# Performance work log

Measured on AMD Instinct MI355X. Metric: run time of the kernel, lower is better.

## Reference

```python
import math
import jax, jax.numpy as jnp
from jax import lax
import numpy as np

D_MODEL = 1024
BATCH = 8
SEQ = 4096
DEPTH = 2
DEC_BATCH = 8
DEC_SEQ = 64

CHUNK = 64
N_META = 16
EPS = 1e-6
F32 = jnp.float32

SSD_HEADS = 8
SSD_HEAD_DIM = 64
SSD_INNER = SSD_HEADS * SSD_HEAD_DIM
SSD_GROUPS = 2
SSD_STATE = 128
SSD_CONV = 4
SSD_CONV_DIM = SSD_INNER + 2 * SSD_GROUPS * SSD_STATE
SSD_IN = SSD_INNER + SSD_CONV_DIM + SSD_HEADS

RW_HEADS = 8
RW_HEAD_DIM = 64
RW_DIM = RW_HEADS * RW_HEAD_DIM
RW_DECAY_LORA = 64
RW_A_LORA = 64
RW_GATE_LORA = 128
RW_IN = 3 * RW_DIM + RW_DECAY_LORA + RW_A_LORA + RW_GATE_LORA
RW_GN_EPS = 64e-5

HG_HEADS = 4
HG_KEY = 128
HG_VAL = 128
HG_KDIM = HG_HEADS * HG_KEY
HG_VDIM = HG_HEADS * HG_VAL
HG_IN = 2 * HG_KDIM + 2 * HG_VDIM

D_MIX = SSD_INNER + RW_DIM + HG_VDIM
N_IN = SSD_IN + RW_IN + HG_IN
D_FF = -(-8 * D_MODEL // (3 * 256)) * 256
EXP_CLAMP = 60.0


def _split(a, sizes):
    return jnp.split(a, np.cumsum(sizes)[:-1].tolist(), axis=-1)


def _rmsnorm(x, w):
    xf = x.astype(F32)
    y = xf * lax.rsqrt(jnp.mean(jnp.square(xf), -1, keepdims=True) + EPS)
    return (y * w.astype(F32)).astype(x.dtype)


def _group_rmsnorm(x, w, n_groups):
    shp = x.shape
    xf = x.astype(F32).reshape(shp[:-1] + (n_groups, shp[-1] // n_groups))
    y = xf * lax.rsqrt(jnp.mean(jnp.square(xf), -1, keepdims=True) + EPS)
    return y.reshape(shp) * w.astype(F32)


def _group_layernorm(x, w, b, n_groups, eps):
    shp = x.shape
    xf = x.astype(F32).reshape(shp[:-1] + (n_groups, shp[-1] // n_groups))
    mu = jnp.mean(xf, -1, keepdims=True)
    var = jnp.mean(jnp.square(xf - mu), -1, keepdims=True)
    y = (xf - mu) * lax.rsqrt(var + eps)
    return y.reshape(shp) * w.astype(F32) + b.astype(F32)


def _masked_exp(diff, mask):
    return jnp.where(mask, jnp.exp(jnp.where(mask, diff, 0.0)), 0.0)


def _causal_conv(u, buf, w, b):
    up = jnp.concatenate([buf.astype(u.dtype), u], axis=1)
    T = u.shape[1]
    y = sum(up[:, j:j + T] * w[j] for j in range(SSD_CONV)) + b
    return jax.nn.silu(y), up[:, -(SSD_CONV - 1):]


def _token_shift(u, prev, mu):
    shifted = jnp.concatenate([prev[:, None].astype(u.dtype), u[:, :-1]], axis=1)
    return u + (shifted - u) * mu, u[:, -1]


def _ssd_chunk_scan(x, loga, Bm, Cm, h0, chunk):
    b, T = x.shape[:2]
    n = T // chunk
    R = SSD_HEADS // SSD_GROUPS
    mask = jnp.tril(jnp.ones((chunk, chunk), bool))[None, :, :, None, None]

    def blocks(a):
        return jnp.moveaxis(a.astype(F32).reshape((b, n, chunk) + a.shape[2:]), 1, 0)

    def step(h, inp):
        xc, ac, bc, cc = inp
        xg = xc.reshape(b, chunk, SSD_GROUPS, R, SSD_HEAD_DIM)
        cum = jnp.cumsum(ac, axis=1).reshape(b, chunk, SSD_GROUPS, R)
        L = _masked_exp(cum[:, :, None] - cum[:, None], mask)
        cb = jnp.einsum('bign,bjgn->bijg', cc, bc)
        y = jnp.einsum('bijgr,bjgrp->bigrp', L * cb[..., None], xg)
        y = y + jnp.einsum('bign,bgrpn->bigrp', cc, h) * jnp.exp(cum)[..., None]
        h = h * jnp.exp(cum[:, -1])[..., None, None] + jnp.einsum(
            'bjgrp,bjgn->bgrpn', xg * jnp.exp(cum[:, -1:] - cum)[..., None], bc)
        return h, y

    hg0 = h0.astype(F32).reshape(b, SSD_GROUPS, R, SSD_HEAD_DIM, SSD_STATE)
    hT, ys = lax.scan(step, hg0, (blocks(x), blocks(loga), blocks(Bm), blocks(Cm)))
    y = jnp.moveaxis(ys, 0, 1).reshape(b, T, SSD_HEADS, SSD_HEAD_DIM)
    return y, hT.reshape(b, SSD_HEADS, SSD_HEAD_DIM, SSD_STATE)


def _gla_chunk_scan(q, k, v, logf, S0, chunk):
    b, T, H, K = q.shape
    n = T // chunk
    mask = jnp.tril(jnp.ones((chunk, chunk), bool))[None, :, :, None, None]

    def blocks(a):
        return jnp.moveaxis(a.astype(F32).reshape((b, n, chunk) + a.shape[2:]), 1, 0)

    def step(S, inp):
        qc, kc, vc, fc = inp
        cum = jnp.cumsum(fc, axis=1)
        dec = _masked_exp(cum[:, :, None] - cum[:, None], mask)
        A = jnp.einsum('bijhk,bjhk->bijh', dec * qc[:, :, None], kc)
        o = jnp.einsum('bijh,bjhv->bihv', A, vc) + jnp.einsum('bihk,bhkv->bihv', qc * jnp.exp(cum), S)
        S = S * jnp.exp(cum[:, -1])[..., None] + jnp.einsum(
            'bjhk,bjhv->bhkv', kc * jnp.exp(cum[:, -1:] - cum), vc)
        return S, o

    ST, os_ = lax.scan(step, S0.astype(F32), tuple(blocks(a) for a in (q, k, v, logf)))
    return jnp.moveaxis(os_, 0, 1).reshape(b, T, H, v.shape[-1]), ST


def _rwkv7_scan(r, w, k, v, a, bb, S0):
    def step(S, inp):
        rt, wt, kt, vt, at, bt = inp
        sa = jnp.einsum('bhvk,bhk->bhv', S, at)
        S = S * wt[:, :, None, :] + sa[..., None] * bt[:, :, None, :] + vt[..., None] * kt[:, :, None, :]
        return S, jnp.einsum('bhvk,bhk->bhv', S, rt)

    xs = tuple(jnp.moveaxis(t.astype(F32), 1, 0) for t in (r, w, k, v, a, bb))
    ST, outs = lax.scan(step, S0.astype(F32), xs)
    return jnp.moveaxis(outs, 0, 1), ST


def _run_segments(scan_fn, arrays, state, segs):
    outs, start = [], 0
    for length, chunk in segs:
        y, state = scan_fn(*[a[:, start:start + length] for a in arrays], state, chunk)
        outs.append(y)
        start += length
    return jnp.concatenate(outs, axis=1), state


def _lower_bounds(logits):
    s = jax.nn.softmax(logits.astype(F32), axis=0)
    return jnp.cumsum(s, axis=0) - s[0]


def _mixer(h, l, ssm0, conv0, rw0, shift0, hg0, segs, p):
    b, T, _ = h.shape
    proj = jnp.einsum('btd,dn->btn', h, p['w_in'][l])
    z, xbc, dt_raw, rw_in, hg_in = _split(proj, [SSD_INNER, SSD_CONV_DIM, SSD_HEADS, RW_IN, HG_IN])

    xbc, conv_new = _causal_conv(xbc, conv0, p['conv_w'][l], p['conv_b'][l])
    xs, Bm, Cm = _split(xbc.astype(F32), [SSD_INNER, SSD_GROUPS * SSD_STATE, SSD_GROUPS * SSD_STATE])
    dt = jax.nn.softplus(dt_raw.astype(F32) + p['dt_bias'][l])
    loga = -jnp.exp(p['a_log'][l].astype(F32)) * dt
    xh = xs.reshape(b, T, SSD_HEADS, SSD_HEAD_DIM)
    y_ssd, ssm_new = _run_segments(
        _ssd_chunk_scan,
        (xh * dt[..., None], loga, Bm.reshape(b, T, SSD_GROUPS, SSD_STATE), Cm.reshape(b, T, SSD_GROUPS, SSD_STATE)),
        ssm0, segs)
    y_ssd = (y_ssd + p['d_skip'][l][:, None] * xh).reshape(b, T, SSD_INNER)
    y_ssd = _group_rmsnorm(y_ssd * jax.nn.silu(z.astype(F32)), p['ssd_norm_w'][l], SSD_GROUPS)

    rw_in, shift_new = _token_shift(rw_in, shift0, p['rw_mu'][l])
    r, k, v, xw, xa, xg = _split(rw_in.astype(F32), [RW_DIM] * 3 + [RW_DECAY_LORA, RW_A_LORA, RW_GATE_LORA])
    logw = -jax.nn.softplus(-(p['rw_w0'][l] + jnp.tanh(xw) @ p['rw_w2'][l])) - 0.5
    decay = jnp.exp(-jnp.exp(logw))
    a = jax.nn.sigmoid(p['rw_a0'][l] + xa @ p['rw_a2'][l])
    g = jax.nn.sigmoid(xg) @ p['rw_g2'][l]
    heads = lambda t: t.reshape(b, T, RW_HEADS, RW_HEAD_DIM)
    kk = heads(k * p['rw_kk'][l])
    kk = kk * lax.rsqrt(jnp.sum(kk * kk, -1, keepdims=True) + 1e-12)
    k = k * (1.0 + (a - 1.0) * p['rw_ka'][l])
    rh, kh, vh, ah = heads(r), heads(k), heads(v), heads(a)
    o_rw, rw_new = _rwkv7_scan(rh, heads(decay), kh, vh, -kk, kk * ah, rw0)
    o_rw = _group_layernorm(o_rw.reshape(b, T, RW_DIM), p['rw_lnx_w'][l], p['rw_lnx_b'][l], RW_HEADS, RW_GN_EPS)
    bonus = jnp.sum(rh * kh * p['rw_rk'][l].reshape(RW_HEADS, RW_HEAD_DIM), -1, keepdims=True) * vh
    y_rw = (o_rw + bonus.reshape(b, T, RW_DIM)) * g

    q, fz, inp, gg = _split(hg_in.astype(F32), [HG_KDIM, HG_KDIM, HG_VDIM, HG_VDIM])
    lb = _lower_bounds(p['hg_lb_logits'])[l]
    logf = jax.nn.log_sigmoid(fz) + jnp.log1p(lb * jnp.exp(jnp.minimum(-fz, EXP_CLAMP)))
    kg = (1.0 - lb) * jax.nn.sigmoid(-fz)
    hk = lambda t: t.reshape(b, T, HG_HEADS, HG_KEY)
    o_hg, hg_new = _run_segments(
        _gla_chunk_scan, (hk(q), hk(kg), inp.reshape(b, T, HG_HEADS, HG_VAL), hk(logf)), hg0, segs)
    y_hg = _group_rmsnorm(o_hg.reshape(b, T, HG_VDIM), p['hg_norm_w'][l], HG_HEADS) * jax.nn.silu(gg)

    y = jnp.concatenate([y_ssd, y_rw, y_hg], axis=-1).astype(h.dtype)
    out = jnp.einsum('btm,md->btd', y, p['w_out'][l])
    dt_ = h.dtype
    return out, (ssm_new.astype(dt_), conv_new.astype(dt_), rw_new.astype(dt_),
                 shift_new.astype(dt_), hg_new.astype(dt_))


def _swiglu(h, wg, wu, wd):
    return (jax.nn.silu(h @ wg) * (h @ wu)) @ wd


def _trunk(x, states, segs, p):
    new = [[] for _ in range(5)]
    for l in range(DEPTH):
        st = [s[l] for s in states]
        m, ns = _mixer(_rmsnorm(x, p['norm1_w'][l]), l, *st, segs, p)
        x = x + m
        x = x + _swiglu(_rmsnorm(x, p['norm2_w'][l]), p['w_gate'][l], p['w_up'][l], p['w_down'][l])
        for lst, s in zip(new, ns):
            lst.append(s)
    return _rmsnorm(x, p['final_norm_w']), [jnp.stack(lst) for lst in new]


def setup_inputs(seed: int = 0) -> dict:
    k = jax.random.split(jax.random.key(seed), 40)

    def nrm(i, shape, scale):
        return jax.random.normal(k[i], shape, jnp.float32) * scale

    L = DEPTH
    dt0 = jnp.exp(jax.random.uniform(k[12], (L, SSD_HEADS), jnp.float32, math.log(1e-3), math.log(1e-1)))
    return {
        'x_prompt': nrm(0, (BATCH, SEQ, D_MODEL), 1.0),
        'x_sample': nrm(1, (DEC_BATCH, DEC_SEQ, D_MODEL), 1.0),
        'state_ssm': nrm(2, (L, DEC_BATCH, SSD_HEADS, SSD_HEAD_DIM, SSD_STATE), 0.1),
        'state_conv': nrm(3, (L, DEC_BATCH, SSD_CONV - 1, SSD_CONV_DIM), 1.0),
        'state_rwkv': nrm(4, (L, DEC_BATCH, RW_HEADS, RW_HEAD_DIM, RW_HEAD_DIM), 0.1),
        'state_shift': nrm(5, (L, DEC_BATCH, RW_IN), 1.0),
# ... rest of the reference not shown
```

## Files before the change

### kernel.hip

```cpp
#include <hip/hip_runtime.h>
#include <hip/hip_bf16.h>
#include <hip/hip_cooperative_groups.h>
#include <cstdio>
namespace cg = cooperative_groups;

#ifndef MEGA
#define MEGA 1
#endif

typedef unsigned short u16;
using bf16x8 = __attribute__((ext_vector_type(8))) short;
using f32x16 = __attribute__((ext_vector_type(16))) float;
using f32x4v = __attribute__((ext_vector_type(4))) float;

constexpr int DM = 1024;
constexpr int M_TOT = 33408;
constexpr int M_PROMPT = 32896;
constexpr int T_P = 4112;
constexpr int LDP = 5376;
constexpr int N_IN = 5384;
constexpr int D_FF = 2816;
constexpr int NBLK16 = M_TOT / 16;
constexpr int C_Z = 0, C_R = 512, C_GG = 1024, C_XBC = 1536, C_K = 2560, C_V = 3072, C_XW = 3584, C_XA = 3648,
              C_XG = 3712, C_Q = 3840, C_F = 4352, C_I = 4864;
// ... 14 lines not shown
  unsigned* bar;
};

__device__ __forceinline__ u16 f2bf(float f) {
  unsigned u = __float_as_uint(f);
  u += 0x7fffu + ((u >> 16) & 1u);
  return (u16)(u >> 16);
}
__device__ __forceinline__ float bf2f(u16 h) { return __uint_as_float(((unsigned)h) << 16); }
__device__ __forceinline__ float frcp_(float x) { return __builtin_amdgcn_rcpf(x); }
__device__ __forceinline__ float sigmoidf_(float x) { return frcp_(1.f + __expf(-x)); }
__device__ __forceinline__ float siluf_(float x) { return x * frcp_(1.f + __expf(-x)); }
__device__ __forceinline__ float softplusf_(float x) { return x > 20.f ? x : log1pf(__expf(x)); }

template <int CTRL>
__device__ __forceinline__ float dppf(float v) {
  return __int_as_float(__builtin_amdgcn_update_dpp(0, __float_as_int(v), CTRL, 0xF, 0xF, true));
}
__device__ __forceinline__ float sum16(float v) {
  v += dppf<0xB1>(v);
  v += dppf<0x4E>(v);
  v += dppf<0x141>(v);
  v += dppf<0x140>(v);
  return v;
}
__device__ __forceinline__ void sum16x2(float& a, float& b) {
  a += dppf<0xB1>(a); b += dppf<0xB1>(b);
  a += dppf<0x4E>(a); b += dppf<0x4E>(b);
  a += dppf<0x141>(a); b += dppf<0x141>(b);
  a += dppf<0x140>(a); b += dppf<0x140>(b);
}

__device__ __forceinline__ float sum8(float v) {
  v += dppf<0xB1>(v);
  v += dppf<0x4E>(v);
  v += dppf<0x141>(v);
  return v;
}
__device__ __forceinline__ void unpack8(const uint4& r, float* f) {
  f[0] = __uint_as_float(r.x << 16); f[1] = __uint_as_float(r.x & 0xffff0000u);
  f[2] = __uint_as_float(r.y << 16); f[3] = __uint_as_float(r.y & 0xffff0000u);
  f[4] = __uint_as_float(r.z << 16); f[5] = __uint_as_float(r.z & 0xffff0000u);
  f[6] = __uint_as_float(r.w << 16); f[7] = __uint_as_float(r.w & 0xffff0000u);
}
__device__ __forceinline__ uint4 pack8(const float* f) {
  uint4 r;
  r.x = f2bf(f[0]) | ((unsigned)f2bf(f[1]) << 16);
  r.y = f2bf(f[2]) | ((unsigned)f2bf(f[3]) << 16);
  r.z = f2bf(f[4]) | ((unsigned)f2bf(f[5]) << 16);
  r.w = f2bf(f[6]) | ((unsigned)f2bf(f[7]) << 16);
  return r;
}
__device__ __forceinline__ void ld8(const float* p, float* f) {
  float4 a = *(const float4*)p, b = *(const float4*)(p + 4);
  f[0] = a.x; f[1] = a.y; f[2] = a.z; f[3] = a.w; f[4] = b.x; f[5] = b.y; f[6] = b.z; f[7] = b.w;
}

struct F8 { float v[8]; };
__device__ __forceinline__ F8 up8(const uint4& r) { F8 f; unpack8(r, f.v); return f; }
__device__ __forceinline__ F8 ldf8(const float* p) { F8 f; ld8(p, f.v); return f; }
__device__ __forceinline__ F8 zero8() { F8 f; for (int e = 0; e < 8; ++e) f.v[e] = 0.f; return f; }
__device__ __forceinline__ float sum64(float v) {
  v = sum16(v);
  v += __shfl_xor(v, 16);
  v += __shfl_xor(v, 32);
  return v;
}

#define NOPK(x) asm("" : "+v"(x))
__device__ __forceinline__ int opaque_tid() {
  int t = threadIdx.x;
  asm volatile("" : "+v"(t));
  return t;
}
__device__ __forceinline__ int opaque_s(int v) {
  asm volatile("" : "+s"(v));
  return v;
}
#define BID opaque_s((int)blockIdx.x)
#define NBLK opaque_s((int)gridDim.x)
__device__ __forceinline__ int seq_base(int s) { return s < 8 ? s * T_P : M_PROMPT + (s - 8) * 64; }
__device__ __forceinline__ int seq_len(int s) { return s < 8 ? T_P : 64; }

__device__ __forceinline__ void phase_embed(const Params& p) {
  const long n4 = (long)M_TOT * 256;
  for (long idx = (long)BID * 256 + threadIdx.x, st_ = (long)NBLK * 256; idx < n4; idx += st_) {
    int m = (int)(idx >> 8), c4 = ((int)idx & 255) * 4;
    const float* src;
    if (m < M_PROMPT) {
      int b = m / T_P, t = m - b * T_P;
      src = (t < 16) ? p.meta + (long)t * DM : p.x_prompt + ((long)b * 4096 + (t - 16)) * DM;
    } else {
      src = p.x_sample + (long)(m - M_PROMPT) * DM;
    }
    float4 v = *(const float4*)(src + c4);
    ushort4 o;
    o.x = f2bf(v.x); o.y = f2bf(v.y); o.z = f2bf(v.z); o.w = f2bf(v.w);
    *(ushort4*)(p.XB + (long)m * DM + c4) = o;
  }
}

template <bool HAS_SCALE>
__device__ __forceinline__ void conv_tile(const float* __restrict__ src, int ldsrc, int srccol0, const float* __restrict__ scale,
                          u16* __restrict__ dst, int K, int k0, int n0, float* tile  ) {
  const int tid = opaque_tid();
  __syncthreads();
  {
    int nn = tid & 63, kb = tid >> 6;
#pragma unroll
    for (int i = 0; i < 16; ++i) {
      int kk = kb + 4 * i;
      float v = src[(long)(k0 + kk) * ldsrc + srccol0 + nn];
      if (HAS_SCALE) v *= scale[k0 + kk];
      tile[kk * 65 + nn] = v;
    }
  }
  __syncthreads();
  {
    int nn = tid >> 2, kq = (tid & 3) * 16;
    u16* d = dst + (long)(n0 + nn) * K + k0 + kq;
#pragma unroll
    for (int j = 0; j < 16; j += 2) {
      unsigned w = f2bf(tile[(kq + j) * 65 + nn]) | ((unsigned)f2bf(tile[(kq + j + 1) * 65 + nn]) << 16);
      *(unsigned*)(d + j) = w;
    }
  }
}

__device__ __forceinline__ int w1_srccol(int n0) {
  if (n0 < 512) return n0;
  if (n0 < 1024) return n0 - 512 + 1544;
  if (n0 < 1536) return n0 - 1024 + 4872;
  if (n0 < 2560) return n0 - 1536 + 512;
  if (n0 < 3840) return n0 - 2560 + 2056;
  return n0 - 3840 + 3336;
}

constexpr int CV_W1 = 16 * 84, CV_WO = 24 * 16, CV_WGU = 16 * 88, CV_WD = 44 * 16;
constexpr int CV_LORA = 32;
constexpr int CV_TOTAL = CV_W1 + CV_WO + CV_WGU + CV_WD + CV_LORA;

__device__ __forceinline__ void phase_convert(const Params& p, int l, float* smem) {
  for (int u = BID, nb_ = NBLK; u < CV_TOTAL; u += nb_) {
    if (u < CV_W1) {
      int kt = u % 16, nt = u / 16;
      conv_tile<true>(p.w_in + (long)l * DM * N_IN, N_IN, w1_srccol(nt * 64), p.norm1_w + l * DM, (p.WB + OFF_W1T), 1024, kt * 64,
                nt * 64, smem);
    } else if (u < CV_W1 + CV_WO) {
      int v = u - CV_W1;
      int kt = v % 24, nt = v / 24;
      conv_tile<false>(p.w_out + (long)l * 1536 * DM, DM, nt * 64, nullptr, (p.WB + OFF_WOT), 1536, kt * 64, nt * 64, smem);
    } else if (u < CV_W1 + CV_WO + CV_WGU) {
      int v = u - CV_W1 - CV_WO;
      int kt = v % 16, nt = v / 16;
      const float* wg = p.w_gate + (long)l * DM * D_FF;
      const float* wu = p.w_up + (long)l * DM * D_FF;
      const float* sc = p.norm2_w + l * DM;
      const int tid = opaque_tid();
      __syncthreads();
      {
        int nn = tid & 63, kb = tid >> 6;
        const float* src = (nn < 32) ? wg : wu;
        int col = nt * 32 + (nn & 31);
#pragma unroll
        for (int i = 0; i < 16; ++i) {
          int kk = kb + 4 * i;
          smem[kk * 65 + nn] = src[(long)(kt * 64 + kk) * D_FF + col] * sc[kt * 64 + kk];
        }
      }
      __syncthreads();
      {
        int nn = tid >> 2, kq = (tid & 3) * 16;
        u16* d = (p.WB + OFF_WGU) + (long)(nt * 64 + nn) * 1024 + kt * 64 + kq;
#pragma unroll
        for (int j = 0; j < 16; j += 2) {
          unsigned w = f2bf(smem[(kq + j) * 65 + nn]) | ((unsigned)f2bf(smem[(kq + j + 1) * 65 + nn]) << 16);
          *(unsigned*)(d + j) = w;
        }
      }
    } else if (u >= CV_W1 + CV_WO + CV_WGU + CV_WD) {
      int v = u - (CV_W1 + CV_WO + CV_WGU + CV_WD);
      const int tid = opaque_tid();
#pragma unroll 4
      for (int i = 0; i < 16; ++i) {
        int e = v * 4096 + i * 256 + tid;
        if (e < 32768) {
          int n = e >> 6, k = e & 63;
          (p.WB + OFF_W2T)[e] = f2bf(p.rw_w2[(long)l * 64 * 512 + k * 512 + n]);
        } else if (e < 65536) {
          int e2 = e - 32768, n = e2 >> 6, k = e2 & 63;
          (p.WB + OFF_A2T)[e2] = f2bf(p.rw_a2[(long)l * 64 * 512 + k * 512 + n]);
        } else {
          int e2 = e - 65536, n = e2 >> 7, k = e2 & 127;
          (p.WB + OFF_G2T)[e2] = f2bf(p.rw_g2[(long)l * 128 * 512 + k * 512 + n]);
        }
      }
    } else {
      int v = u - CV_W1 - CV_WO - CV_WGU;
      int kt = v % 44, nt = v / 44;
      conv_tile<false>(p.w_down + (long)l * D_FF * DM, DM, nt * 64, nullptr, (p.WB + OFF_WDT), D_FF, kt * 64, nt * 64, smem);
    }
  }
}

template <bool WITH_DT>
__device__ __forceinline__ void phase_rowstat(const Params& p, int l, float* smem) {
  const int tid = opaque_tid(), lane = tid & 63, wid = tid >> 6;
  float* dtw = smem;
  if (WITH_DT) {
    __syncthreads();
    const float* w = p.w_in + (long)l * DM * N_IN + 1536;
    const float* nw = p.norm1_w + l * DM;
    for (int i = tid; i < 8192; i += 256) {
      int k = i >> 3, h = i & 7;
      dtw[i] = w[(long)k * N_IN + h] * nw[k];
    }
    __syncthreads();
  }
  for (int blk = BID, nb_ = NBLK; blk < NBLK16; blk += nb_) {
    for (int rr = wid; rr < 16; rr += 4) {
      int m = blk * 16 + rr;
      float ss = 0.f;
      float d[8];
#pragma unroll
      for (int h = 0; h < 8; ++h) d[h] = 0.f;
#pragma unroll 1
      for (int j = 0; j < 4; ++j) {
        int k0 = lane * 4 + 256 * j;
        uint2 raw = *(const uint2*)(p.XB + (long)m * DM + k0);
        float xs[4] = {bf2f((u16)(raw.x & 0xffff)), bf2f((u16)(raw.x >> 16)), bf2f((u16)(raw.y & 0xffff)),
                       bf2f((u16)(raw.y >> 16))};
#pragma unroll
        for (int e = 0; e < 4; ++e) {
          float x = xs[e];
          ss += x * x;
          if (WITH_DT) {
            float4 w0 = *(const float4*)(dtw + (k0 + e) * 8);
            float4 w1 = *(const float4*)(dtw + (k0 + e) * 8 + 4);
            d[0] += x * w0.x; d[1] += x * w0.y; d[2] += x * w0.z; d[3] += x * w0.w;
            d[4] += x * w1.x; d[5] += x * w1.y; d[6] += x * w1.z; d[7] += x * w1.w;
          }
        }
      }
      ss = sum64(ss);
      float rs = rsqrtf(ss * (1.f / 1024.f) + 1e-6f);
      if (WITH_DT) {
#pragma unroll
        for (int h = 0; h < 8; ++h) d[h] = sum64(d[h]);
        if (lane == 0) {
#pragma unroll
          for (int h = 0; h < 8; ++h) (p.FB + FOFF_DTRAW)[(long)m * 8 + h] = d[h] * rs;
        }
      }
      if (lane == 0) (p.FB + FOFF_RS)[m] = rs;
    }
  }
}

constexpr int G_BK = 32, G_LDS_ROW = 80;
constexpr int G_OPER_BYTES = 128 * G_LDS_ROW;
template <int MODE>
__device__ __forceinline__ void phase_gemm(const Params& p, const u16* __restrict__ A, int lda, const u16* __restrict__ Bt, int K,
                           int nN, char* smem) {
  const int tid = opaque_tid(), lane = tid & 63, wid = tid >> 6, wm = wid >> 1, wn = wid & 1;
  const int nM = M_TOT / 128;
  const int ntiles = nM * nN;
  const int nk = K / G_BK;
  const int lrow = tid >> 2, lkc = tid & 3;
  for (int tile = BID, nb_ = NBLK; tile < ntiles; tile += nb_) {
    constexpr int GM = 32;
    int grp = tile / (GM * nN);
    int first_m = grp * GM;
    int gsz = min(GM, nM - first_m);
    int rem = tile - grp * GM * nN;
    int pm = first_m + rem % gsz, pn = rem / gsz;
    const u16* gA = A + (long)(pm * 128 + lrow) * lda + lkc * 8;
    const u16* gB = Bt + (long)(pn * 128 + lrow) * K + lkc * 8;
    f32x16 acc[2][2];
#pragma unroll
    for (int i = 0; i < 2; ++i)
#pragma unroll
      for (int j = 0; j < 2; ++j)
#pragma unroll
        for (int r = 0; r < 16; ++r) acc[i][j][r] = 0.f;
    uint4 xa0, xa1, xb0, xb1, ya0, ya1, yb0, yb1, za0, za1, zb0, zb1;
#define G_LOAD(S, KT)                                                  \
  {                                                                    \
    S##a0 = *(const uint4*)(gA + (KT) * G_BK);                         \
    S##a1 = *(const uint4*)(gA + (long)64 * lda + (KT) * G_BK);        \
    S##b0 = *(const uint4*)(gB + (KT) * G_BK);                         \
    S##b1 = *(const uint4*)(gB + (long)64 * K + (KT) * G_BK);          \
  }
#define G_STORE(S, BUF)                                                \
  {                                                                    \
    char* dA = smem + (BUF) * 2 * G_OPER_BYTES;                        \
    char* dB = dA + G_OPER_BYTES;                                      \
    *(uint4*)(dA + lrow * G_LDS_ROW + lkc * 16) = S##a0;               \
    *(uint4*)(dA + (lrow + 64) * G_LDS_ROW + lkc * 16) = S##a1;        \
    *(uint4*)(dB + lrow * G_LDS_ROW + lkc * 16) = S##b0;               \
    *(uint4*)(dB + (lrow + 64) * G_LDS_ROW + lkc * 16) = S##b1;        \
  }
#define G_COMPUTE(BUF)                                                                           \
  {                                                                                              \
    const char* sA = smem + (BUF) * 2 * G_OPER_BYTES;                                            \
    const char* sB = sA + G_OPER_BYTES;                                                          \
    _Pragma("unroll") for (int ks = 0; ks < 2; ++ks) {                                           \
      bf16x8 af[2], bfr[2];                                                                      \
      const int koff = (ks * 16 + (lane >> 5) * 8) * 2;                                          \
      _Pragma("unroll") for (int i = 0; i < 2; ++i)                                              \
        af[i] = *(const bf16x8*)(sA + (wm * 64 + i * 32 + (lane & 31)) * G_LDS_ROW + koff);      \
      _Pragma("unroll") for (int j = 0; j < 2; ++j)                                              \
        bfr[j] = *(const bf16x8*)(sB + (wn * 64 + j * 32 + (lane & 31)) * G_LDS_ROW + koff);     \
      __builtin_amdgcn_s_setprio(1);                                                             \
      _Pragma("unroll") for (int i = 0; i < 2; ++i)                                              \
        _Pragma("unroll") for (int j = 0; j < 2; ++j)                                            \
          acc[i][j] = __builtin_amdgcn_mfma_f32_32x32x16_bf16(af[i], bfr[j], acc[i][j], 0, 0, 0); \
      __builtin_amdgcn_s_setprio(0);                                                             \
    }                                                                                            \
  }
    G_LOAD(x, 0);
    G_LOAD(y, 1);
    G_LOAD(z, 2);
    __builtin_amdgcn_sched_barrier(0);
    __syncthreads();
    G_STORE(x, 0);
    __syncthreads();
#define G_STEP(T, SNEXT, SFREE, BUF)                          \
    if ((T) < nk) {                                           \
      if ((T) + 1 < nk) G_STORE(SNEXT, (BUF) ^ 1);            \
      if ((T) + 3 < nk) G_LOAD(SFREE, (T) + 3);               \
      __builtin_amdgcn_sched_barrier(0);                      \
      G_COMPUTE(BUF);                                         \
      __builtin_amdgcn_sched_barrier(0);                      \
      __syncthreads();                                        \
    }
    for (int kt = 0; kt < nk; kt += 6) {
      G_STEP(kt + 0, y, x, 0);
      G_STEP(kt + 1, z, y, 1);
      G_STEP(kt + 2, x, z, 0);
      G_STEP(kt + 3, y, x, 1);
      G_STEP(kt + 4, z, y, 0);
      G_STEP(kt + 5, x, z, 1);
    }
#undef G_STEP
#undef G_LOAD
#undef G_STORE
#undef G_COMPUTE
    const int colb = pn * 128 + wn * 64 + (lane & 31);
    const int rowb = pm * 128 + wm * 64 + 4 * (lane >> 5);
    if (MODE == 1) {
#pragma unroll
      for (int i = 0; i < 2; ++i)
#pragma unroll
        for (int r = 0; r < 16; ++r) {
          int row = rowb + i * 32 + (r & 3) + 8 * (r >> 2);
          float rs = (p.FB + FOFF_RS)[row];
#pragma unroll
          for (int j = 0; j < 2; ++j) {
            int col = colb + j * 32;
            u16 v = f2bf(acc[i][j][r] * rs);
            p.PROJ[(long)row * LDP + col] = v;
            if ((row & 15) == 15) {
              int jj = -1;
              if (col >= C_R && col < C_GG) jj = col - C_R;
              else if (col >= C_K && col < C_Q) jj = col - C_K + 512;
              if (jj >= 0) p.BND[(long)(row >> 4) * 1792 + jj] = v;
            }
            if ((row & 15) >= 13 && col >= C_XBC + 512 && col < C_XBC + 1024)
              p.BND2[((long)(row >> 4) * 3 + ((row & 15) - 13)) * 512 + (col - (C_XBC + 512))] = v;
          }
        }
    } else if (MODE == 2) {
#pragma unroll
      for (int i = 0; i < 2; ++i)
#pragma unroll
        for (int r = 0; r < 16; ++r) {
          int row = rowb + i * 32 + (r & 3) + 8 * (r >> 2);
#pragma unroll
          for (int j = 0; j < 2; ++j) {
            int col = colb + j * 32;
            u16* px = p.XB + (long)row * DM + col;
            *px = f2bf(bf2f(*px) + acc[i][j][r]);
          }
        }
    } else {
      const int cact = pn * 64 + wn * 32 + (lane & 31);
      u16* ACT = p.PROJ;
#pragma unroll
      for (int i = 0; i < 2; ++i)
#pragma unroll
        for (int r = 0; r < 16; ++r) {
          int row = rowb + i * 32 + (r & 3) + 8 * (r >> 2);
          float rs = (p.FB + FOFF_RS)[row];
          float g = acc[i][0][r] * rs, u = acc[i][1][r] * rs;
          ACT[(long)row * D_FF + cact] = f2bf(siluf_(g) * u);
        }
    }
  }
}

__device__ __forceinline__ void phase_pre(const Params& p, int l, float* smem) {
  u16* XWb = (u16*)smem;
  u16* XAb = (u16*)smem + 16 * 72;
  constexpr int LDW = 260;
  float* AW = smem + 1152;
  float* AA = smem + 1152 + 16 * LDW;
  const float* mu = p.rw_mu + l * 1792;
  for (int blk = BID, nb_ = NBLK; blk < NBLK16; blk += nb_) {
    const int tid = opaque_tid(), lane = tid & 63, wid = tid >> 6;
    const int T = tid >> 4, Q = tid & 15;
    const int m0 = blk * 16;
    const long m = m0 + T;
    int s, t0;
    if (m0 < M_PROMPT) { s = m0 / T_P; t0 = m0 - s * T_P; } else { s = 8 + (m0 - M_PROMPT) / 64; t0 = (m0 - M_PROMPT) & 63; }
    const bool first = (t0 == 0);
    u16* row = p.PROJ + m * LDP;
    const u16* bndrow = p.BND + (long)(blk > 0 ? blk - 1 : 0) * 1792;
    const float* shrow = p.state_shift + ((long)l * 8 + (s >= 8 ? s - 8 : 0)) * 1792;
    const bool seqstart = first && (T == 0);
#define SHIFT8(DST, J, COL)                                                                 \
    {                                                                                       \
      float cur_[8], pv_[8], mj_[8];                                                        \
      unpack8(*(const uint4*)(row + (COL)), cur_);                                          \
      const u16* ps_ = (T > 0) ? (row - LDP + (COL)) : (bndrow + (J));                      \
      unpack8(*(const uint4*)ps_, pv_);                                                     \
      if (seqstart) {                                                                       \
        if (s >= 8) ld8(shrow + (J), pv_);                                                  \
        else { _Pragma("unroll") for (int e = 0; e < 8; ++e) pv_[e] = 0.f; }                \
      }                                                                                     \
      ld8(mu + (J), mj_);                                                                   \
      _Pragma("unroll") for (int e = 0; e < 8; ++e) DST[e] = cur_[e] + (pv_[e] - cur_[e]) * mj_[e]; \
    }
    __syncthreads();
    {
      float sh0[8], sh1[8];
      SHIFT8(sh0, 1536 + Q * 8, C_XW + Q * 8);
      SHIFT8(sh1, 1664 + Q * 8, C_XG + Q * 8);
      __syncthreads();
      if (Q < 8) {
#pragma unroll
        for (int e = 0; e < 8; ++e) sh0[e] = tanhf(sh0[e]);
        *(uint4*)(XWb + T * 72 + Q * 8) = pack8(sh0);
      } else {
        *(uint4*)(XAb + T * 72 + (Q - 8) * 8) = pack8(sh0);
      }
#pragma unroll
      for (int e = 0; e < 8; ++e) sh1[e] = sigmoidf_(sh1[e]);
      *(uint4*)(row + C_XG + Q * 8) = pack8(sh1);
    }
    __syncthreads();
#pragma unroll 1
    for (int c = 0; c < 2; ++c) {
      {
        bf16x8 axw[2], axa[2];
#pragma unroll
        for (int ks = 0; ks < 2; ++ks) {
          axw[ks] = *(const bf16x8*)(XWb + (lane & 15) * 72 + ks * 32 + (lane >> 4) * 8);
          axa[ks] = *(const bf16x8*)(XAb + (lane & 15) * 72 + ks * 32 + (lane >> 4) * 8);
        }
#pragma unroll
        for (int nt = 0; nt < 4; ++nt) {
          const int ncol = (wid * 4 + nt) * 16 + (lane & 15);
          const int n = c * 256 + ncol;
          f32x4v accw = {0.f, 0.f, 0.f, 0.f}, acca = {0.f, 0.f, 0.f, 0.f};
#pragma unroll
          for (int ks = 0; ks < 2; ++ks) {
            bf16x8 bw = *(const bf16x8*)((p.WB + OFF_W2T) + n * 64 + ks * 32 + (lane >> 4) * 8);
            bf16x8 ba = *(const bf16x8*)((p.WB + OFF_A2T) + n * 64 + ks * 32 + (lane >> 4) * 8);
            accw = __builtin_amdgcn_mfma_f32_16x16x32_bf16(axw[ks], bw, accw, 0, 0, 0);
            acca = __builtin_amdgcn_mfma_f32_16x16x32_bf16(axa[ks], ba, acca, 0, 0, 0);
          }
#pragma unroll
          for (int r = 0; r < 4; ++r) {
            AW[((lane >> 4) * 4 + r) * LDW + ncol] = accw[r];
            AA[((lane >> 4) * 4 + r) * LDW + ncol] = acca[r];
          }
        }
      }
// ... 535 lines not shown
#pragma unroll
        for (int r = 0; r < 4; ++r) GA[((lane >> 4) * 4 + r) * LDG + n] = acc[r];
      }
    }
    __syncthreads();
    u16* row = p.PROJ + m * LDP;
#pragma unroll 1
    for (int g = 0; g < 2; ++g) {
      float y0[8], y1[8], w[8];
      const int c0 = g * 256 + Q * 8, c1 = c0 + 128;
      unpack8(*(const uint4*)(row + C_Z + c0), y0);
      unpack8(*(const uint4*)(row + C_Z + c1), y1);
      float ss = 0.f;
#pragma unroll
      for (int e = 0; e < 8; ++e) ss += y0[e] * y0[e] + y1[e] * y1[e];
      ss = sum16(ss);
      const float rs = rsqrtf(ss * (1.f / 256.f) + 1e-6f);
      ld8(p.ssd_norm_w + l * 512 + c0, w);
#pragma unroll
      for (int e = 0; e < 8; ++e) y0[e] = y0[e] * rs * w[e];
      ld8(p.ssd_norm_w + l * 512 + c1, w);
#pragma unroll
      for (int e = 0; e < 8; ++e) y1[e] = y1[e] * rs * w[e];
      *(uint4*)(row + C_Z + c0) = pack8(y0);
      *(uint4*)(row + C_Z + c1) = pack8(y1);
    }
#pragma unroll 1
    for (int j = 0; j < 4; ++j) {
      const int c0 = j * 128 + Q * 8;
      {
        float oh[8], gg[8], w[8];
        unpack8(*(const uint4*)(row + C_I + c0), oh);
        unpack8(*(const uint4*)(row + C_GG + c0), gg);
        float ss = 0.f;
#pragma unroll
        for (int e = 0; e < 8; ++e) ss += oh[e] * oh[e];
        ss = sum16(ss);
        const float rs = rsqrtf(ss * (1.f / 128.f) + 1e-6f);
        ld8(p.hg_norm_w + l * 512 + c0, w);
#pragma unroll
        for (int e = 0; e < 8; ++e) oh[e] = oh[e] * rs * w[e] * siluf_(gg[e]);
        *(uint4*)(row + C_GG + c0) = pack8(oh);
      }
      {
        float o[8], v[8], w[8], bb[8], ga[8];
        const int head = j * 2 + (Q >> 3);
        unpack8(*(const uint4*)(p.ORW + m * 512 + c0), o);
        unpack8(*(const uint4*)(row + C_V + c0), v);
        float sm = 0.f;
#pragma unroll
        for (int e = 0; e < 8; ++e) sm += o[e];
        const float mean = sum8(sm) * (1.f / 64.f);
        float sv = 0.f;
#pragma unroll
        for (int e = 0; e < 8; ++e) { o[e] -= mean; sv += o[e] * o[e]; }
        const float rstd = rsqrtf(sum8(sv) * (1.f / 64.f) + 64e-5f);
        const float rks = (p.FB + FOFF_RKS)[m * 8 + head];
        ld8(p.rw_lnx_w + l * 512 + c0, w);
        ld8(p.rw_lnx_b + l * 512 + c0, bb);
        ld8(GA + T * LDG + c0, ga);
#pragma unroll
        for (int e = 0; e < 8; ++e) o[e] = (o[e] * rstd * w[e] + bb[e] + rks * v[e]) * ga[e];
        *(uint4*)(row + C_R + c0) = pack8(o);
      }
    }
  }
}

__device__ __forceinline__ void phase_final(const Params& p) {
  const int tid = opaque_tid(), lane = tid & 63, wid = tid >> 6;
  for (int m = BID * 4 + wid, nb_ = NBLK; m < M_TOT; m += nb_ * 4) {
    float* dst;
    if (m < M_PROMPT) {
      int b = m / T_P, t = m - b * T_P;
      if (t < 16) continue;
      dst = p.out + O_YP + ((long)b * 4096 + (t - 16)) * DM;
    } else {
      dst = p.out + O_YS + (long)(m - M_PROMPT) * DM;
    }
    float x[16];
    float ss = 0.f;
#pragma unroll
    for (int j = 0; j < 2; ++j) {
      uint4 raw = *(const uint4*)(p.XB + (long)m * DM + lane * 8 + 512 * j);
      unsigned wv[4] = {raw.x, raw.y, raw.z, raw.w};
#pragma unroll
      for (int e = 0; e < 8; ++e) {
        x[j * 8 + e] = bf2f((u16)((wv[e >> 1] >> ((e & 1) * 16)) & 0xffff));
        ss += x[j * 8 + e] * x[j * 8 + e];
      }
    }
    ss = sum64(ss);
    float rs = rsqrtf(ss * (1.f / 1024.f) + 1e-6f);
#pragma unroll
    for (int j = 0; j < 2; ++j) {
      int k0 = lane * 8 + 512 * j;
      float4 w0 = *(const float4*)(p.final_w + k0), w1 = *(const float4*)(p.final_w + k0 + 4);
      *(float4*)(dst + k0) = make_float4(x[j * 8 + 0] * rs * w0.x, x[j * 8 + 1] * rs * w0.y, x[j * 8 + 2] * rs * w0.z,
                                         x[j * 8 + 3] * rs * w0.w);
      *(float4*)(dst + k0 + 4) = make_float4(x[j * 8 + 4] * rs * w1.x, x[j * 8 + 5] * rs * w1.y,
                                             x[j * 8 + 6] * rs * w1.z, x[j * 8 + 7] * rs * w1.w);
    }
  }
}


#define XB_TMO      128
#define XB_XCNT(j)  (256  + 64 * (j))
#define XB_XSUB(j)  (1280 + 64 * (j))
#define XB_XGEN(j)  (2304 + 64 * (j))
#define XB_TOP      3328
#define XB_TOPGEN   3392
#define XCD_BAR_WORDS 3456
#define XB_SPIN_CAP (1u << 22)
__device__ __forceinline__ unsigned xb_ld(unsigned* p) { return __hip_atomic_load(p, __ATOMIC_RELAXED, __HIP_MEMORY_SCOPE_AGENT); }
__device__ __forceinline__ unsigned xb_add(unsigned* p, unsigned v) { return __hip_atomic_fetch_add(p, v, __ATOMIC_RELAXED, __HIP_MEMORY_SCOPE_AGENT); }
__device__ __forceinline__ unsigned xb_xcc_id() { return (unsigned)__builtin_amdgcn_s_getreg((3 << 11) | 20) & 0xFu; }
#define XB_SPIN(cond, bar) do { unsigned _sp = 0; while (cond) { __builtin_amdgcn_s_sleep(1); \
    if ((++_sp & 255u) == 0u) { if (xb_ld(&(bar)[XB_TMO])) break; if (_sp > XB_SPIN_CAP) { atomicAdd(&(bar)[XB_TMO], 1u); break; } } } } while (0)

__device__ __forceinline__ void xcd_barrier_post(unsigned* bar) {
  if (threadIdx.x == 0) (void)xb_add(&bar[XB_XCNT(xb_xcc_id())], 1u);
}
__device__ __forceinline__ void xcd_barrier_complete(unsigned* bar, unsigned x, unsigned& nloc, unsigned& nx) {
  const unsigned G = gridDim.x;
  unsigned sum, cnt, mine, sp = 0u;
  for (;;) {
    sum = 0u; cnt = 0u; mine = 0u;
#pragma unroll
    for (unsigned j = 0; j < 16; ++j) { const unsigned c = xb_ld(&bar[XB_XCNT(j)]); sum += c; cnt += (c > 0u) ? 1u : 0u; mine = (j == x) ? c : mine; }
    if (sum == G) break;
    __builtin_amdgcn_s_sleep(1);
    if ((++sp & 255u) == 0u) { if (xb_ld(&bar[XB_TMO])) break; if (sp > XB_SPIN_CAP) { atomicAdd(&bar[XB_TMO], 1u); break; } }
  }
  nloc = mine > 0u ? mine : 1u; nx = cnt > 0u ? cnt : 1u;
}
__device__ __forceinline__ void xcd_barrier(unsigned* bar, volatile unsigned* st) {
  asm volatile("s_waitcnt vmcnt(0)" ::: "memory");
  __syncthreads();
  if (threadIdx.x == 0) {
    __builtin_amdgcn_s_waitcnt(0);
    const unsigned x = xb_xcc_id();
    unsigned nloc = st[0], nx = st[1];
    if (nloc == 0u) { xcd_barrier_complete(bar, x, nloc, nx); st[0] = nloc; st[1] = nx; }
    const unsigned old = xb_add(&bar[XB_XSUB(x)], 1u);
    const unsigned gen = old / nloc;
    if (old + 1u == (gen + 1u) * nloc) {
      __builtin_amdgcn_fence(__ATOMIC_RELEASE, "agent");
      asm volatile("s_waitcnt vmcnt(0)" ::: "memory");
      const unsigned og = xb_add(&bar[XB_TOP], 1u);
      const unsigned tg = og / nx;
      if (og + 1u == (tg + 1u) * nx) xb_add(&bar[XB_TOPGEN], 1u);
      else XB_SPIN(xb_ld(&bar[XB_TOPGEN]) == tg, bar);
      __builtin_amdgcn_fence(__ATOMIC_ACQUIRE, "agent");
      xb_add(&bar[XB_XGEN(x)], 1u);
      asm volatile("s_waitcnt vmcnt(0)" ::: "memory");
    } else {
      XB_SPIN(xb_ld(&bar[XB_XGEN(x)]) == gen, bar);
      __builtin_amdgcn_fence(__ATOMIC_ACQUIRE, "agent");
      asm volatile("s_waitcnt vmcnt(0)" ::: "memory");
    }
  }
  __syncthreads();
}

constexpr int SMEM_BYTES = 40960;
__device__ __forceinline__ void run_phase(const Params& p, int ph, char* smem) {
  if (ph == 0) { phase_embed(p); return; }
  if (ph == 19) { phase_final(p); return; }
  int l = (ph - 1) / 9, s = (ph - 1) % 9;
  float* fs = (float*)smem;
  switch (s) {
    case 0: phase_convert(p, l, fs); phase_rowstat<true>(p, l, fs); break;
    case 1: phase_gemm<1>(p, p.XB, DM, (p.WB + OFF_W1T), 1024, LDP / 128, smem); break;
    case 2: phase_pre(p, l, fs); break;
    case 3: phase_scan(p, l, fs); break;
    case 4: phase_post(p, l, fs); break;
    case 5: phase_gemm<2>(p, p.PROJ, LDP, (p.WB + OFF_WOT), 1536, 8, smem); break;
    case 6: phase_rowstat<false>(p, l, fs); break;
    case 7: phase_gemm<3>(p, p.XB, DM, (p.WB + OFF_WGU), 1024, 44, smem); break;
    case 8: phase_gemm<2>(p, p.PROJ, D_FF, (p.WB + OFF_WDT), D_FF, 8, smem); break;
  }
}
constexpr int N_PHASES = 20;

#if MEGA
__global__ void __launch_bounds__(256, 3) k_mega(Params p) {
  __shared__ __attribute__((aligned(16))) char smem[SMEM_BYTES];
  __shared__ uint4 xb_words;
  if (threadIdx.x == 0) { xb_words = make_uint4(0u, 0u, 0u, 0u); }
  __syncthreads();
  cg::grid_group grid = cg::this_grid();
  float* fs = (float*)smem;
  volatile unsigned* xst = (volatile unsigned*)&xb_words;
  xcd_barrier_post(p.bar);
  phase_embed(p);
  grid.sync();
#define GSYNC() do { unsigned* b_ = p.bar; asm volatile("" : "+s"(b_)); xcd_barrier(b_, xst); } while (0)
  {
    const int L0_ = 0;
    int l = opaque_s(L0_);
    phase_convert(p, l, fs);
    phase_rowstat<true>(p, l, fs);
    GSYNC();
    l = opaque_s(l);
    phase_gemm<1>(p, p.XB, DM, (p.WB + OFF_W1T), 1024, LDP / 128, smem);
    GSYNC();
    l = opaque_s(l);
    phase_pre(p, l, fs);
    GSYNC();
    l = opaque_s(l);
    phase_scan(p, l, fs);
    GSYNC();
    l = opaque_s(l);
    phase_post(p, l, fs);
    GSYNC();
    l = opaque_s(l);
    phase_gemm<2>(p, p.PROJ, LDP, (p.WB + OFF_WOT), 1536, 8, smem);
    GSYNC();
    l = opaque_s(l);
    phase_rowstat<false>(p, l, fs);
    GSYNC();
    l = opaque_s(l);
    phase_gemm<3>(p, p.XB, DM, (p.WB + OFF_WGU), 1024, 44, smem);
    GSYNC();
    l = opaque_s(l);
    phase_gemm<2>(p, p.PROJ, D_FF, (p.WB + OFF_WDT), D_FF, 8, smem);
    GSYNC();
  }
  {
    const int L0_ = 1;
    int l = opaque_s(L0_);
    phase_convert(p, l, fs);
    phase_rowstat<true>(p, l, fs);
    GSYNC();
    l = opaque_s(l);
    phase_gemm<1>(p, p.XB, DM, (p.WB + OFF_W1T), 1024, LDP / 128, smem);
    GSYNC();
    l = opaque_s(l);
    phase_pre(p, l, fs);
    GSYNC();
    l = opaque_s(l);
    phase_scan(p, l, fs);
    GSYNC();
    l = opaque_s(l);
    phase_post(p, l, fs);
    GSYNC();
    l = opaque_s(l);
    phase_gemm<2>(p, p.PROJ, LDP, (p.WB + OFF_WOT), 1536, 8, smem);
    GSYNC();
    l = opaque_s(l);
    phase_rowstat<false>(p, l, fs);
    GSYNC();
    l = opaque_s(l);
    phase_gemm<3>(p, p.XB, DM, (p.WB + OFF_WGU), 1024, 44, smem);
    GSYNC();
    l = opaque_s(l);
    phase_gemm<2>(p, p.PROJ, D_FF, (p.WB + OFF_WDT), D_FF, 8, smem);
    GSYNC();
  }
  phase_final(p);
}
#else
template <int PH>
__global__ void __launch_bounds__(256, 3) k_phase(Params p) {
  __shared__ __attribute__((aligned(16))) char smem[SMEM_BYTES];
  run_phase(p, PH, smem);
}
template <int PH>
static void launch_all(const Params& p, int grid, hipStream_t stream) {
  hipLaunchKernelGGL(k_phase<PH>, dim3(grid), dim3(256), 0, stream, p);
  if constexpr (PH + 1 < N_PHASES) launch_all<PH + 1>(p, grid, stream);
}
#endif

extern "C" void kernel_launch(void* const* d_in, const int* in_sizes, int n_in, void* d_out, int out_size, void* d_ws,
                              size_t ws_size, hipStream_t stream) {
  Params p{};
  const float** pf = (const float**)&p;
  for (int i = 0; i < 35; ++i) pf[i] = (const float*)d_in[i];
  p.out = (float*)d_out;
  char* ws = (char*)d_ws;
  size_t off = 0;
  auto take = [&](size_t bytes) { char* r = ws + off; off += (bytes + 255) & ~(size_t)255; return r; };
  p.XB = (u16*)take((size_t)M_TOT * DM * 2);
  p.PROJ = (u16*)take((size_t)M_TOT * LDP * 2);
  p.WB = (u16*)take((size_t)WB_TOTAL * 2);
  p.BND = (u16*)take((size_t)NBLK16 * 1792 * 2);
  p.BND2 = (u16*)take((size_t)NBLK16 * 3 * 512 * 2);
  p.ORW = (u16*)take((size_t)M_TOT * 512 * 2);
  p.FB = (float*)take((size_t)FB_TOTAL * 4);
  p.bar = (unsigned*)take((size_t)XCD_BAR_WORDS * 4);
  p.RWX = (u16*)d_out;
  if (off > ws_size) fprintf(stderr, "workspace too small: need %zu have %zu\n", off, ws_size);
#if MEGA
  static int grid_blocks = 0;
  if (!grid_blocks) {
    int dev = 0, cus = 0, per_cu = 0;
    hipGetDevice(&dev);
    hipDeviceGetAttribute(&cus, hipDeviceAttributeMultiprocessorCount, dev);
    hipOccupancyMaxActiveBlocksPerMultiprocessor(&per_cu, k_mega, 256, 0);
    if (per_cu > 3) per_cu = 3;
    grid_blocks = cus * per_cu;
  }
  hipMemsetAsync(p.bar, 0, (size_t)XCD_BAR_WORDS * 4, stream);
  void* args[] = {&p};
  hipError_t e = hipLaunchCooperativeKernel((void*)k_mega, dim3(grid_blocks), dim3(256), args, 0, stream);
  if (e != hipSuccess) fprintf(stderr, "cooperative launch failed: %s (grid %d)\n", hipGetErrorString(e), grid_blocks);
#else
  launch_all<0>(p, 768, stream);
#endif
}
```

Measured before the change: 7.227 ms.

## Store activations and weights in 128x32 tiled blocks for contiguous GEMM loads

Switches the XB activation buffer, the converted weight matrices, and the SwiGLU activation output to a blocked 128-row by 32-column tile layout. Each GEMM k-step then reads one contiguous 8 KB block per operand instead of 128 strided rows. The goal is better coalescing and fewer DRAM pages and TLB entries touched in the GEMM loads. In exchange, every other reader and writer of XB (embed, rowstat, residual epilogue, final) has to compute tiled offsets, and any consumer the change missed would read wrong data.

```diff
diff --git a/kernel.hip b/kernel.hip
--- a/kernel.hip
+++ b/kernel.hip
@@ -120,6 +120,7 @@
 __device__ __forceinline__ int seq_base(int s) { return s < 8 ? s * T_P : M_PROMPT + (s - 8) * 64; }
 __device__ __forceinline__ int seq_len(int s) { return s < 8 ? T_P : 64; }
 
+__device__ __forceinline__ long xb_off(int m, int k);
 __device__ __forceinline__ void phase_embed(const Params& p) {
   const long n4 = (long)M_TOT * 256;
   for (long idx = (long)BID * 256 + threadIdx.x, st_ = (long)NBLK * 256; idx < n4; idx += st_) {
@@ -134,10 +135,14 @@
     float4 v = *(const float4*)(src + c4);
     ushort4 o;
     o.x = f2bf(v.x); o.y = f2bf(v.y); o.z = f2bf(v.z); o.w = f2bf(v.w);
-    *(ushort4*)(p.XB + (long)m * DM + c4) = o;
-  }
-}
-
+    *(ushort4*)(p.XB + xb_off(m, c4)) = o;
+  }
+}
+
+__device__ __forceinline__ long xb_off(int m, int k) { return ((long)(m >> 7) * 32 + (k >> 5)) * 4096 + (m & 127) * 32 + (k & 31); }
+__device__ __forceinline__ long wtile_off(int n, int k, int K) {
+  return ((long)(n >> 7) * (K >> 5) + (k >> 5)) * 4096 + (n & 127) * 32 + (k & 31);
+}
 template <bool HAS_SCALE>
 __device__ __forceinline__ void conv_tile(const float* __restrict__ src, int ldsrc, int srccol0, const float* __restrict__ scale,
                           u16* __restrict__ dst, int K, int k0, int n0, float* tile  ) {
@@ -156,7 +161,7 @@
   __syncthreads();
   {
     int nn = tid >> 2, kq = (tid & 3) * 16;
-    u16* d = dst + (long)(n0 + nn) * K + k0 + kq;
+    u16* d = dst + wtile_off(n0 + nn, k0 + kq, K);
 #pragma unroll
     for (int j = 0; j < 16; j += 2) {
       unsigned w = f2bf(tile[(kq + j) * 65 + nn]) | ((unsigned)f2bf(tile[(kq + j + 1) * 65 + nn]) << 16);
@@ -209,7 +214,7 @@
       __syncthreads();
       {
         int nn = tid >> 2, kq = (tid & 3) * 16;
-        u16* d = (p.WB + OFF_WGU) + (long)(nt * 64 + nn) * 1024 + kt * 64 + kq;
+        u16* d = (p.WB + OFF_WGU) + wtile_off(nt * 64 + nn, kt * 64 + kq, 1024);
 #pragma unroll
         for (int j = 0; j < 16; j += 2) {
           unsigned w = f2bf(smem[(kq + j) * 65 + nn]) | ((unsigned)f2bf(smem[(kq + j + 1) * 65 + nn]) << 16);
@@ -265,7 +270,7 @@
 #pragma unroll 1
       for (int j = 0; j < 4; ++j) {
         int k0 = lane * 4 + 256 * j;
-        uint2 raw = *(const uint2*)(p.XB + (long)m * DM + k0);
+        uint2 raw = *(const uint2*)(p.XB + xb_off(m, k0));
         float xs[4] = {bf2f((u16)(raw.x & 0xffff)), bf2f((u16)(raw.x >> 16)), bf2f((u16)(raw.y & 0xffff)),
                        bf2f((u16)(raw.y >> 16))};
 #pragma unroll
@@ -297,7 +302,7 @@
 
 constexpr int G_BK = 32, G_LDS_ROW = 80;
 constexpr int G_OPER_BYTES = 128 * G_LDS_ROW;
-template <int MODE>
+template <int MODE, bool A_TILED>
 __device__ __forceinline__ void phase_gemm(const Params& p, const u16* __restrict__ A, int lda, const u16* __restrict__ Bt, int K,
                            int nN, char* smem) {
   const int tid = opaque_tid(), lane = tid & 63, wid = tid >> 6, wm = wid >> 1, wn = wid & 1;
@@ -312,8 +317,9 @@
     int gsz = min(GM, nM - first_m);
     int rem = tile - grp * GM * nN;
     int pm = first_m + rem % gsz, pn = rem / gsz;
-    const u16* gA = A + (long)(pm * 128 + lrow) * lda + lkc * 8;
-    const u16* gB = Bt + (long)(pn * 128 + lrow) * K + lkc * 8;
+    const u16* gA = A_TILED ? A + (long)pm * (K >> 5) * 4096 + lrow * 32 + lkc * 8
+                            : A + (long)(pm * 128 + lrow) * lda + lkc * 8;
+    const u16* gB = Bt + (long)pn * (K >> 5) * 4096 + lrow * 32 + lkc * 8;
     f32x16 acc[2][2];
 #pragma unroll
     for (int i = 0; i < 2; ++i)
@@ -324,10 +330,10 @@
     uint4 xa0, xa1, xb0, xb1, ya0, ya1, yb0, yb1, za0, za1, zb0, zb1;
 #define G_LOAD(S, KT)                                                  \
   {                                                                    \
-    S##a0 = *(const uint4*)(gA + (KT) * G_BK);                         \
-    S##a1 = *(const uint4*)(gA + (long)64 * lda + (KT) * G_BK);        \
-    S##b0 = *(const uint4*)(gB + (KT) * G_BK);                         \
-    S##b1 = *(const uint4*)(gB + (long)64 * K + (KT) * G_BK);          \
+    S##a0 = *(const uint4*)(A_TILED ? gA + (long)(KT) * 4096 : gA + (KT) * G_BK);                          \
+    S##a1 = *(const uint4*)(A_TILED ? gA + (long)(KT) * 4096 + 2048 : gA + (long)64 * lda + (KT) * G_BK);  \
+    S##b0 = *(const uint4*)(gB + (long)(KT) * 4096);                   \
+    S##b1 = *(const uint4*)(gB + (long)(KT) * 4096 + 2048);            \
   }
 #define G_STORE(S, BUF)                                                \
   {                                                                    \
@@ -417,7 +423,7 @@
 #pragma unroll
           for (int j = 0; j < 2; ++j) {
             int col = colb + j * 32;
-            u16* px = p.XB + (long)row * DM + col;
+            u16* px = p.XB + xb_off(row, col);
             *px = f2bf(bf2f(*px) + acc[i][j][r]);
           }
         }
@@ -431,7 +437,7 @@
           int row = rowb + i * 32 + (r & 3) + 8 * (r >> 2);
           float rs = (p.FB + FOFF_RS)[row];
           float g = acc[i][0][r] * rs, u = acc[i][1][r] * rs;
-          ACT[(long)row * D_FF + cact] = f2bf(siluf_(g) * u);
+          ACT[wtile_off(row, cact, D_FF)] = f2bf(siluf_(g) * u);
         }
     }
   }
@@ -1133,7 +1139,7 @@
     float ss = 0.f;
 #pragma unroll
     for (int j = 0; j < 2; ++j) {
-      uint4 raw = *(const uint4*)(p.XB + (long)m * DM + lane * 8 + 512 * j);
+      uint4 raw = *(const uint4*)(p.XB + xb_off(m, lane * 8 + 512 * j));
       unsigned wv[4] = {raw.x, raw.y, raw.z, raw.w};
 #pragma unroll
       for (int e = 0; e < 8; ++e) {
@@ -1223,14 +1229,14 @@
   float* fs = (float*)smem;
   switch (s) {
     case 0: phase_convert(p, l, fs); phase_rowstat<true>(p, l, fs); break;
-    case 1: phase_gemm<1>(p, p.XB, DM, (p.WB + OFF_W1T), 1024, LDP / 128, smem); break;
+    case 1: phase_gemm<1, true>(p, p.XB, DM, (p.WB + OFF_W1T), 1024, LDP / 128, smem); break;
     case 2: phase_pre(p, l, fs); break;
     case 3: phase_scan(p, l, fs); break;
     case 4: phase_post(p, l, fs); break;
-    case 5: phase_gemm<2>(p, p.PROJ, LDP, (p.WB + OFF_WOT), 1536, 8, smem); break;
+    case 5: phase_gemm<2, false>(p, p.PROJ, LDP, (p.WB + OFF_WOT), 1536, 8, smem); break;
     case 6: phase_rowstat<false>(p, l, fs); break;
-    case 7: phase_gemm<3>(p, p.XB, DM, (p.WB + OFF_WGU), 1024, 44, smem); break;
-    case 8: phase_gemm<2>(p, p.PROJ, D_FF, (p.WB + OFF_WDT), D_FF, 8, smem); break;
+    case 7: phase_gemm<3, true>(p, p.XB, DM, (p.WB + OFF_WGU), 1024, 44, smem); break;
+    case 8: phase_gemm<2, true>(p, p.PROJ, D_FF, (p.WB + OFF_WDT), D_FF, 8, smem); break;
   }
 }
 constexpr int N_PHASES = 20;
@@ -1255,7 +1261,7 @@
     phase_rowstat<true>(p, l, fs);
     GSYNC();
     l = opaque_s(l);
-    phase_gemm<1>(p, p.XB, DM, (p.WB + OFF_W1T), 1024, LDP / 128, smem);
+    phase_gemm<1, true>(p, p.XB, DM, (p.WB + OFF_W1T), 1024, LDP / 128, smem);
     GSYNC();
     l = opaque_s(l);
     phase_pre(p, l, fs);
@@ -1267,16 +1273,16 @@
     phase_post(p, l, fs);
     GSYNC();
     l = opaque_s(l);
-    phase_gemm<2>(p, p.PROJ, LDP, (p.WB + OFF_WOT), 1536, 8, smem);
+    phase_gemm<2, false>(p, p.PROJ, LDP, (p.WB + OFF_WOT), 1536, 8, smem);
     GSYNC();
     l = opaque_s(l);
     phase_rowstat<false>(p, l, fs);
     GSYNC();
     l = opaque_s(l);
-    phase_gemm<3>(p, p.XB, DM, (p.WB + OFF_WGU), 1024, 44, smem);
-    GSYNC();
-    l = opaque_s(l);
-    phase_gemm<2>(p, p.PROJ, D_FF, (p.WB + OFF_WDT), D_FF, 8, smem);
+    phase_gemm<3, true>(p, p.XB, DM, (p.WB + OFF_WGU), 1024, 44, smem);
+    GSYNC();
+    l = opaque_s(l);
+    phase_gemm<2, true>(p, p.PROJ, D_FF, (p.WB + OFF_WDT), D_FF, 8, smem);
     GSYNC();
   }
   {
@@ -1286,7 +1292,7 @@
     phase_rowstat<true>(p, l, fs);
     GSYNC();
     l = opaque_s(l);
-    phase_gemm<1>(p, p.XB, DM, (p.WB + OFF_W1T), 1024, LDP / 128, smem);
+    phase_gemm<1, true>(p, p.XB, DM, (p.WB + OFF_W1T), 1024, LDP / 128, smem);
     GSYNC();
     l = opaque_s(l);
     phase_pre(p, l, fs);
@@ -1298,16 +1304,16 @@
     phase_post(p, l, fs);
     GSYNC();
     l = opaque_s(l);
-    phase_gemm<2>(p, p.PROJ, LDP, (p.WB + OFF_WOT), 1536, 8, smem);
+    phase_gemm<2, false>(p, p.PROJ, LDP, (p.WB + OFF_WOT), 1536, 8, smem);
     GSYNC();
     l = opaque_s(l);
     phase_rowstat<false>(p, l, fs);
     GSYNC();
     l = opaque_s(l);
-    phase_gemm<3>(p, p.XB, DM, (p.WB + OFF_WGU), 1024, 44, smem);
-    GSYNC();
-    l = opaque_s(l);
-    phase_gemm<2>(p, p.PROJ, D_FF, (p.WB + OFF_WDT), D_FF, 8, smem);
+    phase_gemm<3, true>(p, p.XB, DM, (p.WB + OFF_WGU), 1024, 44, smem);
+    GSYNC();
+    l = opaque_s(l);
+    phase_gemm<2, true>(p, p.PROJ, D_FF, (p.WB + OFF_WDT), D_FF, 8, smem);
     GSYNC();
   }
   phase_final(p);
```

Result: faster. 7.038 ms (-2.6%).
